# Optimization experiments

Measured on AMD Instinct MI355X. Metric: run time of the kernel, lower is better.

## Reference

```python
"""One inference step of a hybrid decoder trunk (DEPTH layers) for a prompt group and a sample group that share the same weights.

Each layer has two sub-layers, each with sandwich RMSNorm and adaLN (shift/scale/gate) from a per-sequence conditioning vector c:
  1) a parallel head-group token mixer. ONE combined input projection W_in: D -> [u_A | v_A | B | C | h] (5*1024 columns).
     Group A (8 heads x 128) is a chunked gMLP spatial-gating unit: u * (tril(W_s[head]) v_norm + b[head]) over chunks of 128 positions.
     Group B (8 channel groups x 128) is a short gated convolution: B * causal_dwconv3(C * h).
     Each group's output is RMSNormed with its own gain, the two are concatenated and passed through ONE output projection W_out.
  2) a gated ConvFFN: up-projection -> causal depthwise conv (width 3) -> silu(gate) * value -> down-projection.

Inputs:
  x_prompt (BATCH, SEQ, D_MODEL), x_sample (DEC_BATCH, DEC_SEQ, D_MODEL)
  state_conv_mix (DEC_BATCH, DEPTH, 2, W_B)        last 2 rows of the conv input C*h per layer
  state_conv_ffn (DEC_BATCH, DEPTH, 2, 2*D_FF)     last 2 up-projected rows per layer
  c_prompt (BATCH, D_MODEL), c_sample (DEC_BATCH, D_MODEL), then weights stacked over DEPTH.
Returns the tuple
  (y_prompt (BATCH, SEQ, D_MODEL),
   y_sample (DEC_BATCH, DEC_SEQ, D_MODEL),
   new_conv_mix_prompt (BATCH, DEPTH, 2, W_B),
   new_conv_mix_sample (DEC_BATCH, DEPTH, 2, W_B),
   new_conv_ffn_prompt (BATCH, DEPTH, 2, 2*D_FF),
   new_conv_ffn_sample (DEC_BATCH, DEPTH, 2, 2*D_FF),
   chunk_v_prompt (BATCH, DEPTH, rows of last open chunk, W_A),
   chunk_v_sample (DEC_BATCH, DEPTH, rows of last open chunk, W_A)).
The chunk mixer takes no state input: the sample tokens start a new 128-aligned chunk at position PAST_LEN.
"""
import jax, jax.numpy as jnp
from jax import lax

D_MODEL = 2048
BATCH = 4
SEQ = 2048
DEPTH = 4
DEC_BATCH = 128
DEC_SEQ = 8

CHUNK = 128
N_HEADS_A = 8
HEAD_DIM_A = 128
W_A = N_HEADS_A * HEAD_DIM_A
W_B = D_MODEL - W_A
CONV_W = 3
D_FF = 5632
N_MOD = 6
IN_COLS = 2 * W_A + 3 * W_B
EPS = 1e-6


def rmsnorm(x, g):
    xf = x.astype(jnp.float32)
    y = xf * lax.rsqrt(jnp.mean(xf * xf, axis=-1, keepdims=True) + EPS)
    return (y * g.astype(jnp.float32)).astype(x.dtype)


def causal_conv3(x, past, w, b=None):
    """Depthwise causal conv of width 3 over positions.
    x: (B, T, C), past: (B, 2, C) previous inputs, w: (3, C).
    y[t] = w0*x[t-2] + w1*x[t-1] + w2*x[t] (+ b). Returns y and the last 2 input rows."""
    xp = jnp.concatenate([past.astype(x.dtype), x], axis=1)
    y = w[0] * xp[:, :-2] + w[1] * xp[:, 1:-1] + w[2] * xp[:, 2:]
    if b is not None:
        y = y + b
    return y, xp[:, -(CONV_W - 1):]


def chunk_spatial_gate(z, g_v, w_s, b_s):
    """gMLP spatial gating per head over 128-position chunks aligned with the segment start.
    z: (B, T, 2*W_A) = gelu(channel projection); w_s: (N_HEADS_A, CHUNK, CHUNK); b_s: (N_HEADS_A, CHUNK).
    out[t] = u[t] * (sum_{s<=t in chunk} W_s[t,s] v_norm[s] + b[t]).
    Returns out (B, T, W_A) and v_norm rows of the last (open) chunk."""
    bsz, t_len, _ = z.shape
    u, v = z[..., :W_A], z[..., W_A:]
    v = rmsnorm(v, g_v)
    blk = CHUNK if t_len >= CHUNK else t_len
    n_c = -(-t_len // blk)
    t_pad = n_c * blk
    vp = jnp.pad(v, ((0, 0), (0, t_pad - t_len), (0, 0)))
    vp = vp.reshape(bsz, n_c, blk, N_HEADS_A, HEAD_DIM_A)
    mask = jnp.tril(jnp.ones((blk, blk), dtype=bool))
    w = jnp.where(mask[None], w_s[:, :blk, :blk], jnp.zeros((), w_s.dtype))
    mixed = jnp.einsum('hts,bnshd->bnthd', w, vp)
    mixed = mixed + jnp.transpose(b_s[:, :blk])[None, None, :, :, None]
    mixed = mixed.reshape(bsz, t_pad, W_A)[:, :t_len]
    start = ((t_len - 1) // CHUNK) * CHUNK
    return u * mixed, v[:, start:]


def layer(x, c, past_mix, past_ffn, w_ada, b_ada, g_pre_mix, g_post_mix, g_pre_ffn, g_post_ffn,
          w_in, g_v, w_spatial, b_spatial, w_conv_mix, g_out_a, g_out_b, w_out,
          w_up, w_conv_ffn, b_conv_ffn, w_down):
    mod = jax.nn.silu(c) @ w_ada + b_ada
    sh1, sc1, gt1, sh2, sc2, gt2 = jnp.split(mod[:, None, :], N_MOD, axis=-1)

    h = rmsnorm(x, g_pre_mix) * (1 + sc1) + sh1
    proj = h @ w_in
    z_a = proj[..., :2 * W_A]
    gate_b = proj[..., 2 * W_A:2 * W_A + W_B]
    gate_c = proj[..., 2 * W_A + W_B:2 * W_A + 2 * W_B]
    h_b = proj[..., 2 * W_A + 2 * W_B:]
    out_a, v_rows = chunk_spatial_gate(jax.nn.gelu(z_a), g_v, w_spatial, b_spatial)
    conv_out, new_mix = causal_conv3(gate_c * h_b, past_mix, w_conv_mix)
    out_b = gate_b * conv_out
    merged = jnp.concatenate([rmsnorm(out_a, g_out_a), rmsnorm(out_b, g_out_b)], axis=-1) @ w_out
    x = x + gt1 * rmsnorm(merged, g_post_mix)

    h = rmsnorm(x, g_pre_ffn) * (1 + sc2) + sh2
    up = h @ w_up
    up_c, new_ffn = causal_conv3(up, past_ffn, w_conv_ffn, b_conv_ffn)
    ff = (jax.nn.silu(up_c[..., :D_FF]) * up_c[..., D_FF:]) @ w_down
    x = x + gt2 * rmsnorm(ff, g_post_ffn)
    return x, new_mix, new_ffn, v_rows


def run_trunk(x, c, past_mix, past_ffn, w_ada, b_ada, g_pre_mix, g_post_mix, g_pre_ffn, g_post_ffn,
              w_in, g_v, w_spatial, b_spatial, w_conv_mix, g_out_a, g_out_b, w_out,
              w_up, w_conv_ffn, b_conv_ffn, w_down):
    """past_mix: (B, DEPTH, 2, W_B), past_ffn: (B, DEPTH, 2, 2*D_FF)."""
    mixes, ffns, vrows = [], [], []
    for l in range(DEPTH):
        x, nm, nf, vr = layer(x, c, past_mix[:, l], past_ffn[:, l], w_ada[l], b_ada[l],
                              g_pre_mix[l], g_post_mix[l], g_pre_ffn[l], g_post_ffn[l],
                              w_in[l], g_v[l], w_spatial[l], b_spatial[l], w_conv_mix[l],
                              g_out_a[l], g_out_b[l], w_out[l],
                              w_up[l], w_conv_ffn[l], b_conv_ffn[l], w_down[l])
        mixes.append(nm)
        ffns.append(nf)
        vrows.append(vr)
    return x, jnp.stack(mixes, axis=1), jnp.stack(ffns, axis=1), jnp.stack(vrows, axis=1)


def setup_inputs(seed: int = 0) -> dict:
    key = jax.random.key(seed)
    ks = jax.random.split(key, 26)
    f32 = jnp.float32
    nrm = lambda k, shape, s: jax.random.normal(k, shape, f32) * s
    gain = lambda k, shape: 1.0 + 0.05 * jax.random.normal(k, shape, f32)
    return {
        "x_prompt": nrm(ks[0], (BATCH, SEQ, D_MODEL), 1.0),
        "x_sample": nrm(ks[1], (DEC_BATCH, DEC_SEQ, D_MODEL), 1.0),
        "state_conv_mix": nrm(ks[2], (DEC_BATCH, DEPTH, CONV_W - 1, W_B), 1.0),
        "state_conv_ffn": nrm(ks[3], (DEC_BATCH, DEPTH, CONV_W - 1, 2 * D_FF), 1.0),
        "c_prompt": nrm(ks[4], (BATCH, D_MODEL), 1.0),
        "c_sample": nrm(ks[5], (DEC_BATCH, D_MODEL), 1.0),
        "w_ada": nrm(ks[6], (DEPTH, D_MODEL, N_MOD * D_MODEL), 0.5 * D_MODEL ** -0.5),
        "b_ada": nrm(ks[7], (DEPTH, N_MOD * D_MODEL), 0.02),
        "g_pre_mix": gain(ks[8], (DEPTH, D_MODEL)),
        "g_post_mix": gain(ks[9], (DEPTH, D_MODEL)),
        "g_pre_ffn": gain(ks[10], (DEPTH, D_MODEL)),
        "g_post_ffn": gain(ks[11], (DEPTH, D_MODEL)),
        "w_in": nrm(ks[12], (DEPTH, D_MODEL, IN_COLS), D_MODEL ** -0.5),
        "g_v": gain(ks[13], (DEPTH, W_A)),
        "w_spatial": nrm(ks[14], (DEPTH, N_HEADS_A, CHUNK, CHUNK), 0.5 * CHUNK ** -0.5),
        "b_spatial": 1.0 + nrm(ks[15], (DEPTH, N_HEADS_A, CHUNK), 0.02),
        "w_conv_mix": nrm(ks[16], (DEPTH, CONV_W, W_B), CONV_W ** -0.5),
        "g_out_a": gain(ks[17], (DEPTH, W_A)),
        "g_out_b": gain(ks[18], (DEPTH, W_B)),
        "w_out": nrm(ks[19], (DEPTH, W_A + W_B, D_MODEL), (W_A + W_B) ** -0.5),
        "w_up": nrm(ks[20], (DEPTH, D_MODEL, 2 * D_FF), D_MODEL ** -0.5),
        "w_conv_ffn": nrm(ks[21], (DEPTH, CONV_W, 2 * D_FF), CONV_W ** -0.5),
        "b_conv_ffn": nrm(ks[22], (DEPTH, 2 * D_FF), 0.02),
        "w_down": nrm(ks[23], (DEPTH, D_FF, D_MODEL), D_FF ** -0.5),
    }


def reference(x_prompt, x_sample, state_conv_mix, state_conv_ffn, c_prompt, c_sample,
              w_ada, b_ada, g_pre_mix, g_post_mix, g_pre_ffn, g_post_ffn,
              w_in, g_v, w_spatial, b_spatial, w_conv_mix, g_out_a, g_out_b, w_out,
              w_up, w_conv_ffn, b_conv_ffn, w_down):
    weights = (w_ada, b_ada, g_pre_mix, g_post_mix, g_pre_ffn, g_post_ffn,
               w_in, g_v, w_spatial, b_spatial, w_conv_mix, g_out_a, g_out_b, w_out,
               w_up, w_conv_ffn, b_conv_ffn, w_down)
    bp = x_prompt.shape[0]
    zero_mix = jnp.zeros((bp, DEPTH, CONV_W - 1, W_B), x_prompt.dtype)
    zero_ffn = jnp.zeros((bp, DEPTH, CONV_W - 1, 2 * D_FF), x_prompt.dtype)
    y_prompt, mix_p, ffn_p, vrows_p = run_trunk(x_prompt, c_prompt, zero_mix, zero_ffn, *weights)
    y_sample, mix_s, ffn_s, vrows_s = run_trunk(x_sample, c_sample, state_conv_mix, state_conv_ffn, *weights)
    return (y_prompt, y_sample, mix_p, mix_s, ffn_p, ffn_s, vrows_p, vrows_s)
```

## Files before the change

kernel.hip:

```cpp
#include <hip/hip_runtime.h>
#include <cstdio>
#include <cstdint>
#ifndef MK_PER_PHASE
#define MK_PER_PHASE 0
#endif
#ifndef REP_GEMM
#define REP_GEMM 1
#endif
#ifndef REP_PRO
#define REP_PRO 1
#endif
#ifndef REP_MIX
#define REP_MIX 1
#endif
#ifndef REP_CONV
#define REP_CONV 1
#endif
#ifndef REP_ROW
#define REP_ROW 1
#endif
#ifndef REP_BAR
#define REP_BAR 1
#endif
#define GG0(...) for (int _r = 0; _r < REP_GEMM; ++_r) { __VA_ARGS__ }
// ... 208 lines not shown
            PG8_WAIT_V(6); PG8_BAR; PG8_MMA(1, 1, At, B1); PG8_BAR;
            PG8_LDB(B0, 1, 0); PG8_SCHED; PG8_LDA(At, 1, 0); PG8_STAGE(PG8_SA(0, 1), a2 + hstep, voffA);
            PG8_WAIT_L(8); PG8_BAR; PG8_WAIT_L(0); PG8_MMA(0, 0, At, B0); PG8_BAR; PG8_SCHED;
            PG8_LDB(B1, 1, 1); PG8_STAGE(PG8_SB(1, 0), b3, voffB);
            PG8_BAR; PG8_WAIT_L(0); PG8_MMA(0, 1, At, B1); PG8_BAR;
            PG8_LDA(At, 1, 1); PG8_STAGE(PG8_SA(1, 0), a3, voffA);
            PG8_BAR; PG8_WAIT_L(0); PG8_MMA(1, 0, At, B0); PG8_BAR; PG8_SCHED;
            PG8_STAGE(PG8_SB(1, 1), b3 + hstep, voffB);
            PG8_WAIT_V(6); PG8_BAR; PG8_MMA(1, 1, At, B1); PG8_BAR;
            }
        }
        if constexpr (ALIGN_EPI) { if (wr == 0) PG8_BAR; }
        if constexpr (!Epi::AFTER_DRAIN) { E(acc, cur, wr, wc, fr, fq); S.done(cur); }
        if (!has_next) break;
#pragma unroll
        for (int a = 0; a < 2; ++a)
#pragma unroll
            for (int b = 0; b < 2; ++b)
#pragma unroll
                for (int m = 0; m < 4; ++m)
#pragma unroll
                    for (int n = 0; n < 2; ++n) acc[a][b][m][n] = (f32x4){0.f, 0.f, 0.f, 0.f};
        cur = nxt; cA = nA; cB = nB; ++ui;
        if constexpr (ALIGN_EPI) { if (wr == 1) PG8_BAR; }
    }
    PG8_WAIT_V(0);
    if constexpr (!ALIGN_EPI) { if (wr == 0) PG8_BAR; }
    PG8_BAR;
    if constexpr (Epi::AFTER_DRAIN) { E.fused(acc, cur, wr, wc, fr, fq, lds, wid, lane); S.done(cur); }
#undef PG8_SA
#undef PG8_SB
#undef PG8_STAGE
#undef PG8_LDA
#undef PG8_LDB
#undef PG8_MMA
#undef PG8_WAIT_V
#undef PG8_WAIT_L
#undef PG8_BAR
#undef PG8_SCHED
}
}

constexpr int DM = 2048, NP = 4, TP = 2048, NL = 4, NS = 128, TS = 8;
constexpr int MP = NP * TP, MS = NS * TS, M = MP + MS;
constexpr int WA = 1024, WB = 1024, INC = 5120, FF = 5632, FF2 = 2 * FF, NMOD = 6 * DM, NMODALL = NL * NMOD;
constexpr int NSEQ = NP + NS;
constexpr float EPS = 1e-6f;
constexpr size_t O_YP = 0, O_YS = O_YP + (size_t)MP * DM, O_MIXP = O_YS + (size_t)MS * DM, O_MIXS = O_MIXP + (size_t)NP * NL * 2 * WB,
                 O_FFNP = O_MIXS + (size_t)NS * NL * 2 * WB, O_FFNS = O_FFNP + (size_t)NP * NL * 2 * FF2, O_CVP = O_FFNS + (size_t)NS * NL * 2 * FF2,
                 O_CVS = O_CVP + (size_t)NP * NL * 128 * WA, O_END = O_CVS + (size_t)NS * NL * TS * WA;
static_assert(O_END == 38141952, "output size");
constexpr size_t MiB = 1u << 20;
constexpr size_t WS_CTL = 0, CTL_ZERO_BYTES = 1 * MiB;
constexpr size_t WS_SC = 1 * MiB;
constexpr size_t WS_MOD = 2 * MiB;
constexpr size_t WS_WIN = 50 * MiB, WS_WOUT = 130 * MiB, WS_WUP = 162 * MiB, WS_WDN = 338 * MiB, WS_WADA = 426 * MiB;
constexpr size_t WS_X = 618 * MiB, WS_H = 690 * MiB, WS_PROJ = 726 * MiB, WS_MRG = 816 * MiB, WS_YB = 852 * MiB, WS_UP = 924 * MiB, WS_ACT = 1122 * MiB, WS_PART = 1221 * MiB, WS_END = 1285 * MiB;
static_assert(WS_MOD + (size_t)256 * NMODALL * 4 <= WS_WIN && WS_WIN + (size_t)NL * INC * DM * 2 <= WS_WOUT && WS_WOUT + (size_t)NL * DM * DM * 2 <= WS_WUP &&
              WS_WUP + (size_t)NL * FF2 * DM * 2 <= WS_WDN && WS_WDN + (size_t)NL * DM * FF * 2 <= WS_WADA && WS_WADA + (size_t)NMODALL * DM * 2 <= WS_X &&
              WS_X + (size_t)M * DM * 4 <= WS_H && WS_H + (size_t)M * DM * 2 <= WS_PROJ && WS_PROJ + (size_t)M * INC * 2 <= WS_MRG && WS_MRG + (size_t)M * DM * 2 <= WS_YB &&
              WS_YB + (size_t)M * DM * 2 <= WS_UP && WS_UP + (size_t)M * FF2 * 2 <= WS_ACT && WS_ACT + (size_t)M * FF * 2 <= WS_PART && WS_PART + (size_t)8 * MS * DM * 4 <= WS_END, "d_ws map");
constexpr int CW_BAR = 4096;
constexpr int RING_BYTES = 131072;
constexpr int MISC_OFF = RING_BYTES;
constexpr int TAB_OFF = RING_BYTES + 1024;
constexpr int LDS_BYTES = 147456;
constexpr int NWAVES = 8, NTHREADS = 512;
constexpr int NPHASES = 3 + 8 * NL;

#define GAS __attribute__((address_space(1)))
#define LAS __attribute__((address_space(3)))
typedef unsigned short bf16;
typedef unsigned v4u __attribute__((ext_vector_type(4)));
typedef unsigned v2u __attribute__((ext_vector_type(2)));
typedef float f32x4 __attribute__((ext_vector_type(4)));
typedef short bf16x8 __attribute__((ext_vector_type(8)));
typedef short s16x4 __attribute__((ext_vector_type(4)));
typedef GAS unsigned gu32;
#define RLX_AGENT __ATOMIC_RELAXED, __HIP_MEMORY_SCOPE_AGENT
#define LDS_WAIT() asm volatile("s_waitcnt lgkmcnt(0)" ::: "memory")
#define VM_WAIT() asm volatile("s_waitcnt vmcnt(0)" ::: "memory")
__device__ __forceinline__ unsigned pk2(float lo, float hi) { return pg8::cvt_pk_bf16(lo, hi); }
__device__ __forceinline__ float bflo(unsigned w) { return __builtin_bit_cast(float, w << 16); }
__device__ __forceinline__ float bfhi(unsigned w) { return __builtin_bit_cast(float, w & 0xffff0000u); }
__device__ __forceinline__ void unpack8(const v4u w, float (&f)[8]) { f[0] = bflo(w.x); f[1] = bfhi(w.x); f[2] = bflo(w.y); f[3] = bfhi(w.y); f[4] = bflo(w.z); f[5] = bfhi(w.z); f[6] = bflo(w.w); f[7] = bfhi(w.w); }
__device__ __forceinline__ v4u pack8(const float (&f)[8]) { v4u w; w.x = pk2(f[0], f[1]); w.y = pk2(f[2], f[3]); w.z = pk2(f[4], f[5]); w.w = pk2(f[6], f[7]); return w; }
__device__ __forceinline__ float wave_sum(float v) {
#pragma unroll
    for (int o = 1; o < 64; o <<= 1) v += __shfl_xor(v, o);
    return v;
}
__device__ __forceinline__ float silu_f(float x) { return x * __builtin_amdgcn_rcpf(1.0f + __builtin_amdgcn_exp2f(-1.4426950409f * x)); }

#define XB_TMO      128
#define XB_XCNT(j)  (256  + 64 * (j))
#define XB_XSUB(j)  (1280 + 64 * (j))
#define XB_XGEN(j)  (2304 + 64 * (j))
#define XB_TOP      3328
#define XB_TOPGEN   3392
#define XCD_BAR_WORDS 3456
#define XB_SPIN_CAP (1u << 18)

__device__ __forceinline__ unsigned xb_ld(unsigned* p)              { return __hip_atomic_load(p, __ATOMIC_RELAXED, __HIP_MEMORY_SCOPE_AGENT); }
__device__ __forceinline__ unsigned xb_add(unsigned* p, unsigned v) { return __hip_atomic_fetch_add(p, v, __ATOMIC_RELAXED, __HIP_MEMORY_SCOPE_AGENT); }
__device__ __forceinline__ unsigned xb_xcc_id() { return (unsigned)__builtin_amdgcn_s_getreg((3 << 11) | 20) & 0xFu; }
#define XB_SPIN(cond, bar) do { unsigned _sp = 0; while (cond) { __builtin_amdgcn_s_sleep(1); \
    if ((++_sp & 255u) == 0u) { if (xb_ld(&(bar)[XB_TMO])) break; if (_sp > XB_SPIN_CAP) { atomicAdd(&(bar)[XB_TMO], 1u); break; } } } } while (0)

struct XcdBarrier {
    unsigned* bar; unsigned x;
    volatile LAS unsigned* st;
};

__device__ __forceinline__ XcdBarrier xcd_barrier_post(unsigned* bar, volatile LAS unsigned* st) {
    XcdBarrier b; b.bar = bar; b.x = xb_xcc_id(); b.st = st;
    if (threadIdx.x == 0) (void)xb_add(&bar[XB_XCNT(b.x)], 1u);
    return b;
}
__device__ __forceinline__ void xcd_barrier_complete(unsigned* bar, unsigned x, unsigned& nloc, unsigned& nx) {
    const unsigned G = gridDim.x * gridDim.y * gridDim.z;
    unsigned sum, cnt, mine, sp = 0u;
    for (;;) {
        sum = 0u; cnt = 0u; mine = 0u;
#pragma unroll
        for (unsigned j = 0; j < 16; ++j) { const unsigned c = xb_ld(&bar[XB_XCNT(j)]); sum += c; cnt += (c > 0u) ? 1u : 0u; mine = (j == x) ? c : mine; }
        if (sum == G) break;
        __builtin_amdgcn_s_sleep(1);
        if ((++sp & 255u) == 0u) { if (xb_ld(&bar[XB_TMO])) break; if (sp > XB_SPIN_CAP) { atomicAdd(&bar[XB_TMO], 1u); break; } }
    }
    nloc = mine > 0u ? mine : 1u; nx = cnt > 0u ? cnt : 1u;
}

__device__ __forceinline__ void xcd_barrier(const XcdBarrier& b) {
    asm volatile("s_waitcnt vmcnt(0)" ::: "memory");
    __syncthreads();
    if (threadIdx.x == 0) {
        unsigned* bar = b.bar;
        __builtin_amdgcn_s_waitcnt(0);
        unsigned nloc = b.st[0], nx = b.st[1];
        if (nloc == 0u) { xcd_barrier_complete(bar, b.x, nloc, nx); b.st[0] = nloc; b.st[1] = nx; }
        const unsigned old = xb_add(&bar[XB_XSUB(b.x)], 1u);
        const unsigned gen = old / nloc;
        if (old + 1u == (gen + 1u) * nloc) {
            __builtin_amdgcn_fence(__ATOMIC_RELEASE, "agent");
            asm volatile("s_waitcnt vmcnt(0)" ::: "memory");
            const unsigned og = xb_add(&bar[XB_TOP], 1u);
            const unsigned tg = og / nx;
            if (og + 1u == (tg + 1u) * nx) xb_add(&bar[XB_TOPGEN], 1u);
            else XB_SPIN(xb_ld(&bar[XB_TOPGEN]) == tg, bar);
            __builtin_amdgcn_fence(__ATOMIC_ACQUIRE, "agent");
            xb_add(&bar[XB_XGEN(b.x)], 1u);
            asm volatile("s_waitcnt vmcnt(0)" ::: "memory");
        } else {
            XB_SPIN(xb_ld(&bar[XB_XGEN(b.x)]) == gen, bar);
            __builtin_amdgcn_fence(__ATOMIC_ACQUIRE, "agent");
            asm volatile("s_waitcnt vmcnt(0)" ::: "memory");
        }
    }
    __syncthreads();
}


struct Ctx {
    LAS unsigned char* lds;
    int tid, lane, wave, G, bid;
};
__device__ __forceinline__ unsigned long long karg_u64(int byte_off) {
    unsigned long long p; const unsigned long long ka = (unsigned long long)__builtin_amdgcn_kernarg_segment_ptr();
    asm volatile("s_load_dwordx2 %0, %1, %2\n\ts_waitcnt lgkmcnt(0)" : "=s"(p) : "s"(ka), "i"(byte_off) : "memory");
    return p;
}
__device__ __forceinline__ const float* karg(int k) { return (const float*)(const GAS float*)karg_u64(8 * k); }
__device__ __forceinline__ unsigned char* kws() { return (unsigned char*)(GAS unsigned char*)karg_u64(200); }
__device__ __forceinline__ float* kout() { return (float*)(GAS float*)karg_u64(192); }
__device__ __forceinline__ int opqv(int v) { asm volatile("" : "+v"(v)); return v; }
__device__ __forceinline__ int seq_of(int m) { return m < MP ? (m >> 11) : NP + ((m - MP) >> 3); }

__device__ __forceinline__ void p0_transpose_item(const float* W, int K, int N, bf16* WT, LAS float* T, int item, int lane) {
    const int nblk = N >> 6, kb = item / nblk, nb = item - kb * nblk;
    const float* src = W + (size_t)(64 * kb + (lane >> 4)) * N + 64 * nb + 4 * (lane & 15);
    f32x4 v[16];
#pragma unroll
    for (int i = 0; i < 16; ++i) v[i] = __builtin_nontemporal_load((const f32x4*)(src + (size_t)(4 * i) * N));
#pragma unroll
    for (int i = 0; i < 16; ++i) { const int k = 4 * i + (lane >> 4); *(LAS f32x4*)(T + k * 64 + ((4 * (lane & 15)) ^ (((k >> 3) & 7) << 2))) = v[i]; }
    LDS_WAIT(); asm volatile("" ::: "memory");
    const int c = lane & 7, nn = lane >> 3;
    bf16* dst = WT + (size_t)(64 * nb + nn) * K + 64 * kb + 8 * c;
#pragma unroll
    for (int ps = 0; ps < 8; ++ps) {
        const LAS float* t = T + (8 * c) * 64 + ((8 * ps + nn) ^ (c << 2));
        v4u o; o.x = pk2(t[0 * 64], t[1 * 64]); o.y = pk2(t[2 * 64], t[3 * 64]); o.z = pk2(t[4 * 64], t[5 * 64]); o.w = pk2(t[6 * 64], t[7 * 64]);
        *(v4u*)(dst + (size_t)(8 * ps) * K) = o;
    }
    LDS_WAIT(); asm volatile("" ::: "memory");
}
__device__ __forceinline__ void p0a_prologue(Ctx& F) {
    unsigned char* const ws = kws();
    const int lane = opqv(F.lane);
    const int gw = F.bid * NWAVES + F.wave, NGW = F.G * NWAVES;
    LAS float* T = (LAS float*)(F.lds + F.wave * 16384);
    constexpr int I_IN = (DM / 64) * (INC / 64), I_OUT = (DM / 64) * (DM / 64), I_UP = (DM / 64) * (FF2 / 64), I_DN = (FF / 64) * (DM / 64), I_ADA = (DM / 64) * (NMOD / 64);
    constexpr int I_LAYER = I_IN + I_OUT + I_UP + I_DN + I_ADA;
    for (int it = gw; it < NL * I_LAYER; it += NGW) {
        const int l = it / I_LAYER; int r = it - l * I_LAYER;
        const float* W; bf16* WT; int K, N;
        if (r < I_IN)                      { W = karg(12) + (size_t)l * DM * INC;  WT = ((bf16*)(ws + WS_WIN))  + (size_t)l * INC * DM;  K = DM; N = INC; }
        else if ((r -= I_IN) < I_OUT)      { W = karg(19) + (size_t)l * DM * DM;   WT = ((bf16*)(ws + WS_WOUT)) + (size_t)l * DM * DM;   K = DM; N = DM; }
        else if ((r -= I_OUT) < I_UP)      { W = karg(20) + (size_t)l * DM * FF2;  WT = ((bf16*)(ws + WS_WUP))  + (size_t)l * FF2 * DM;  K = DM; N = FF2; }
        else if ((r -= I_UP) < I_DN)       { W = karg(23) + (size_t)l * FF * DM;   WT = ((bf16*)(ws + WS_WDN))  + (size_t)l * DM * FF;   K = FF; N = DM; }
        else { r -= I_DN;                    W = karg(6)  + (size_t)l * DM * NMOD; WT = ((bf16*)(ws + WS_WADA)) + (size_t)l * NMOD * DM; K = DM; N = NMOD; }
        p0_transpose_item(W, K, N, WT, T, r, lane);
    }
    for (int r = gw; r < 256; r += NGW) {
        v2u* o = (v2u*)(((bf16*)(ws + WS_SC)) + (size_t)r * DM) + lane;
        if (r < NSEQ) { const f32x4* c = (const f32x4*)(r < NP ? karg(4) + (size_t)r * DM : karg(5) + (size_t)(r - NP) * DM) + lane;
#pragma unroll
            for (int j = 0; j < 8; ++j) { const f32x4 v = c[64 * j]; v2u w; w.x = pk2(silu_f(v.x), silu_f(v.y)); w.y = pk2(silu_f(v.z), silu_f(v.w)); o[64 * j] = w; } }
        else {
#pragma unroll
            for (int j = 0; j < 8; ++j) o[64 * j] = (v2u){0u, 0u}; }
    }
}
__device__ __forceinline__ const float* x_in_row(const Ctx& F, int m) { return m < MP ? karg(0) + (size_t)m * DM : karg(1) + (size_t)(m - MP) * DM; }
__device__ __forceinline__ void norm_mod_store(const f32x4 (&x)[8], const float* g, const float* sc, const float* sh, bf16* hrow, int lane) {
    float ss = 0.f;
#pragma unroll
    for (int j = 0; j < 8; ++j) ss += (x[j].x * x[j].x + x[j].y * x[j].y) + (x[j].z * x[j].z + x[j].w * x[j].w);
    const float rs = __builtin_amdgcn_rsqf(wave_sum(ss) * (1.0f / DM) + EPS);
    v2u* o = (v2u*)hrow + lane;
#pragma unroll
    for (int j = 0; j < 8; ++j) { const f32x4 gv = ((const f32x4*)g)[lane + 64 * j], sv = ((const f32x4*)sc)[lane + 64 * j], hv = ((const f32x4*)sh)[lane + 64 * j];
        const f32x4 h = x[j] * rs * gv * (sv + 1.0f) + hv; v2u w; w.x = pk2(h.x, h.y); w.y = pk2(h.z, h.w); o[64 * j] = w; }
}
__device__ __forceinline__ void p0c_h0(Ctx& F) {
    unsigned char* const ws = kws();
    const int lane = opqv(F.lane);
    const int gw = F.bid * NWAVES + F.wave, NGW = F.G * NWAVES;
    for (int m = gw; m < M; m += NGW) {
        const float* mod = ((float*)(ws + WS_MOD)) + (size_t)seq_of(m) * NMODALL;
        const f32x4* xr = (const f32x4*)x_in_row(F, m) + lane; f32x4 x[8];
#pragma unroll
        for (int j = 0; j < 8; ++j) x[j] = xr[64 * j];
        norm_mod_store(x, karg(8), mod + DM, mod, ((bf16*)(ws + WS_H)) + (size_t)m * DM, lane);
    }
}
template <bool MID> __device__ __forceinline__ void row_finish(f32x4 (&x)[8], const f32x4 (&y)[8], int m, int l, bool fin, const float* gpost, const float* gpre, unsigned char* ws, float* out, int lane) {
    const float* mod = ((float*)(ws + WS_MOD)) + (size_t)seq_of(m) * NMODALL + (size_t)l * NMOD;
    const float* gt = mod + (MID ? 2 : 5) * DM;
    const float* sc = MID ? mod + 4 * DM : mod + NMOD + DM;
    const float* sh = MID ? mod + 3 * DM : mod + NMOD;
    float ss = 0.f;
#pragma unroll
    for (int j = 0; j < 8; ++j) ss += (y[j].x * y[j].x + y[j].y * y[j].y) + (y[j].z * y[j].z + y[j].w * y[j].w);
    const float rs = __builtin_amdgcn_rsqf(wave_sum(ss) * (1.0f / DM) + EPS);
#pragma unroll
    for (int j = 0; j < 8; ++j) { const f32x4 gp = ((const f32x4*)gpost)[lane + 64 * j], gv = ((const f32x4*)gt)[lane + 64 * j]; x[j] = x[j] + gv * (y[j] * rs * gp); }
    if (fin) { f32x4* o = (f32x4*)(out + (size_t)m * DM) + lane;
#pragma unroll
        for (int j = 0; j < 8; ++j) o[64 * j] = x[j]; }
    else { f32x4* o = (f32x4*)(((float*)(ws + WS_X)) + (size_t)m * DM) + lane;
#pragma unroll
        for (int j = 0; j < 8; ++j) o[64 * j] = x[j];
        norm_mod_store(x, gpre, sc, sh, ((bf16*)(ws + WS_H)) + (size_t)m * DM, lane); }
}
template <bool MID> __device__ __forceinline__ void row_update(Ctx& F, int l) {
    unsigned char* const ws = kws();
    float* const out = kout();
    const int lane = opqv(F.lane);
    const int gw = F.bid * NWAVES + F.wave, NGW = F.G * NWAVES;
    const bool fin = !MID && (l == NL - 1);
    const float* gpost = (MID ? karg(9) : karg(11)) + (size_t)l * DM;
    const float* gpre = MID ? karg(10) + (size_t)l * DM : karg(8) + (size_t)(l + 1 < NL ? l + 1 : l) * DM;
    for (int ms = NGW - 1 - gw; ms < MS; ms += NGW) {
        const int m = MP + ms;
        const f32x4* xr = (const f32x4*)((MID && l == 0) ? x_in_row(F, m) : ((float*)(ws + WS_X)) + (size_t)m * DM) + lane;
        const f32x4* pr = (const f32x4*)(((float*)(ws + WS_PART)) + (size_t)ms * DM) + lane;
        f32x4 y[8], x[8];
#pragma unroll
        for (int j = 0; j < 8; ++j) { x[j] = xr[64 * j]; y[j] = pr[64 * j]; }
#pragma unroll
        for (int ks = 1; ks < 8; ++ks) {
#pragma unroll
            for (int j = 0; j < 8; ++j) y[j] = y[j] + pr[(size_t)ks * (MS * DM / 4) + 64 * j]; }
        row_finish<MID>(x, y, m, l, fin, gpost, gpre, ws, out, lane);
    }
    for (int m0 = gw; m0 < MP; m0 += 2 * NGW) {
        const int m1 = m0 + NGW; const bool two = m1 < MP;
        const int m1c = two ? m1 : m0;
        const f32x4* xr0 = (const f32x4*)((MID && l == 0) ? x_in_row(F, m0) : ((float*)(ws + WS_X)) + (size_t)m0 * DM) + lane;
        const f32x4* xr1 = (const f32x4*)((MID && l == 0) ? x_in_row(F, m1c) : ((float*)(ws + WS_X)) + (size_t)m1c * DM) + lane;
        const v2u* yr0 = (const v2u*)(((bf16*)(ws + WS_YB)) + (size_t)m0 * DM) + lane;
        const v2u* yr1 = (const v2u*)(((bf16*)(ws + WS_YB)) + (size_t)m1c * DM) + lane;
        f32x4 x0[8], x1[8], y0[8], y1[8]; v2u yb0[8], yb1[8];
#pragma unroll
        for (int j = 0; j < 8; ++j) { yb0[j] = yr0[64 * j]; yb1[j] = yr1[64 * j]; x0[j] = xr0[64 * j]; x1[j] = xr1[64 * j]; }
#pragma unroll
        for (int j = 0; j < 8; ++j) { y0[j] = (f32x4){bflo(yb0[j].x), bfhi(yb0[j].x), bflo(yb0[j].y), bfhi(yb0[j].y)}; y1[j] = (f32x4){bflo(yb1[j].x), bfhi(yb1[j].x), bflo(yb1[j].y), bfhi(yb1[j].y)}; }
        row_finish<MID>(x0, y0, m0, l, fin, gpost, gpre, ws, out, lane);
        if (two) row_finish<MID>(x1, y1, m1, l, fin, gpost, gpre, ws, out, lane);
    }
}
__device__ __forceinline__ s16x4 lds_tr16(LAS unsigned char* p) { return __builtin_bit_cast(s16x4, __builtin_amdgcn_ds_read_tr16_b64_v4i16((LAS s16x4*)p)); }
__device__ __forceinline__ void mixer_a_unit(Ctx& F, int l, int u) {
    unsigned char* const ws = kws();
    float* const out = kout();
    const int lane = opqv(F.lane), h = F.wave;
    const bool samp = u >= 64;
    const int bsel = u >> 4, ci = u & 15;
    const int m0 = samp ? MP + (u - 64) * 128 : bsel * TP + ci * 128;
    const bf16* P = ((bf16*)(ws + WS_PROJ)) + (size_t)m0 * INC;
    LAS float* R = (LAS float*)(F.lds + TAB_OFF);
    LAS float* SSQ = R + 128;
    __syncthreads();
    {
        const float* gv = karg(13) + (size_t)l * WA;
        const bool wr_rows = samp || ci == 15;
        for (int i = 0; i < 16; ++i) {
            const int s = 16 * h + i;
            const bf16* vr = P + (size_t)s * INC + WA;
            const v4u a = *(const v4u*)(vr + 8 * lane), b = *(const v4u*)(vr + 512 + 8 * lane);
            float fa[8], fb[8]; unpack8(a, fa); unpack8(b, fb);
            float ss = 0.f;
#pragma unroll
            for (int j = 0; j < 8; ++j) ss += fa[j] * fa[j] + fb[j] * fb[j];
            const float r = __builtin_amdgcn_rsqf(wave_sum(ss) * (1.0f / WA) + EPS);
            if (lane == 0) R[s] = r;
            if (wr_rows) {
                float* o = samp ? out + O_CVS + ((size_t)(((u - 64) * 16 + (s >> 3)) * NL + l) * TS + (s & 7)) * WA
                                : out + O_CVP + ((size_t)(bsel * NL + l) * 128 + s) * WA;
                const f32x4 g0 = *(const f32x4*)(gv + 8 * lane), g1 = *(const f32x4*)(gv + 8 * lane + 4), g2 = *(const f32x4*)(gv + 512 + 8 * lane), g3 = *(const f32x4*)(gv + 512 + 8 * lane + 4);
                *(f32x4*)(o + 8 * lane) = (f32x4){fa[0], fa[1], fa[2], fa[3]} * r * g0; *(f32x4*)(o + 8 * lane + 4) = (f32x4){fa[4], fa[5], fa[6], fa[7]} * r * g1;
                *(f32x4*)(o + 512 + 8 * lane) = (f32x4){fb[0], fb[1], fb[2], fb[3]} * r * g2; *(f32x4*)(o + 512 + 8 * lane + 4) = (f32x4){fb[4], fb[5], fb[6], fb[7]} * r * g3;
            }
        }
    }
    __syncthreads();
    LAS unsigned char* vt = F.lds + h * 16384;
    const float* Wsp = karg(14) + ((size_t)l * 8 + h) * 128 * 128;
    const float* bsp = karg(15) + (size_t)(l * 8 + h) * 128;
    const float* gvh = karg(13) + (size_t)l * WA + 128 * h;
    const float* gah = karg(17) + (size_t)l * WA + 128 * h;
    const int g = lane >> 4, i16 = lane & 15, q = i16 >> 2, p = i16 & 3;
#pragma unroll 1
    for (int dh = 0; dh < 2; ++dh) {
#pragma unroll
        for (int it = 0; it < 16; ++it) { const int s = it * 8 + (lane >> 3);
            const v4u x = *(const v4u*)(P + (size_t)s * INC + WA + 128 * h + 64 * dh + 8 * (lane & 7));
            *(LAS v4u*)(vt + s * 128 + (lane & 7) * 16) = x; }
        LDS_WAIT(); asm volatile("" ::: "memory");
        bf16x8 vf[4][4];
#pragma unroll
        for (int ks = 0; ks < 4; ++ks)
#pragma unroll
            for (int nt = 0; nt < 4; ++nt) { LAS unsigned char* a = vt + (32 * ks + 8 * g + q) * 128 + (16 * nt + 4 * p) * 2;
                const s16x4 lo = lds_tr16(a), hi = lds_tr16(a + 4 * 128);
                vf[ks][nt] = (bf16x8){lo[0], lo[1], lo[2], lo[3], hi[0], hi[1], hi[2], hi[3]}; }
#pragma unroll 1
        for (int tm = 0; tm < 8; ++tm) {
            const int t = 16 * tm + i16;
            const int tl = samp ? (t & 7) : t;
            const int nks = (tm >> 1) + 1;
            f32x4 acc[4];
#pragma unroll
            for (int nt = 0; nt < 4; ++nt) acc[nt] = (f32x4){0.f, 0.f, 0.f, 0.f};
#pragma unroll
            for (int ks = 0; ks < 4; ++ks) {
                if (ks < nks) {
                    const int s0 = 32 * ks + 8 * g;
                    const int sl0 = samp ? 0 : s0;
                    const bool blk = samp ? ((s0 >> 3) == (t >> 3)) : true;
                    const float* wp = Wsp + (size_t)tl * 128 + sl0;
                    const f32x4 w0 = *(const f32x4*)wp, w1 = *(const f32x4*)(wp + 4);
                    float w[8] = {w0.x, w0.y, w0.z, w0.w, w1.x, w1.y, w1.z, w1.w};
                    const f32x4 r0 = *(const LAS f32x4*)(R + s0), r1 = *(const LAS f32x4*)(R + s0 + 4);
                    const float rr[8] = {r0.x, r0.y, r0.z, r0.w, r1.x, r1.y, r1.z, r1.w};
#pragma unroll
                    for (int j = 0; j < 8; ++j) w[j] = (blk && (sl0 + j <= tl)) ? w[j] * rr[j] : 0.f;
                    v4u ww; ww.x = pk2(w[0], w[1]); ww.y = pk2(w[2], w[3]); ww.z = pk2(w[4], w[5]); ww.w = pk2(w[6], w[7]);
                    const bf16x8 wf = __builtin_bit_cast(bf16x8, ww);
#pragma unroll
                    for (int nt = 0; nt < 4; ++nt) acc[nt] = __builtin_amdgcn_mfma_f32_16x16x32_bf16(vf[ks][nt], wf, acc[nt], 0, 0, 0);
                }
            }
            const float bias = bsp[tl];
            const size_t m = (size_t)m0 + t;
            float ss = 0.f;
#pragma unroll
            for (int nt = 0; nt < 4; ++nt) {
                const int d = 64 * dh + 16 * nt + 4 * g;
                const v2u uw = *(const v2u*)(P + (size_t)t * INC + 128 * h + d);
                const f32x4 uu = (f32x4){bflo(uw.x), bfhi(uw.x), bflo(uw.y), bfhi(uw.y)};
                const f32x4 gv4 = *(const f32x4*)(gvh + d), ga4 = *(const f32x4*)(gah + d);
                const f32x4 o = uu * (acc[nt] * gv4 + bias);
                ss += (o.x * o.x + o.y * o.y) + (o.z * o.z + o.w * o.w);
                const f32x4 og = o * ga4; v2u w2; w2.x = pk2(og.x, og.y); w2.y = pk2(og.z, og.w);
                *(v2u*)(((bf16*)(ws + WS_MRG)) + m * DM + 128 * h + d) = w2;
            }
            ss += __shfl_xor(ss, 16); ss += __shfl_xor(ss, 32);
            if (g == 0) SSQ[(t * 8 + h) * 2 + dh] = ss;
        }
        LDS_WAIT(); asm volatile("" ::: "memory");
    }
    __syncthreads();
    for (int i = 0; i < 16; ++i) {
        const int s = 16 * h + i;
        const LAS f32x4* qq = (const LAS f32x4*)(SSQ + s * 16); const f32x4 q0 = qq[0], q1 = qq[1], q2 = qq[2], q3 = qq[3];
        const float tot = (((q0.x + q0.y) + (q0.z + q0.w)) + ((q1.x + q1.y) + (q1.z + q1.w))) + (((q2.x + q2.y) + (q2.z + q2.w)) + ((q3.x + q3.y) + (q3.z + q3.w)));
        const float ra = __builtin_amdgcn_rsqf(tot * (1.0f / WA) + EPS);
        bf16* row = ((bf16*)(ws + WS_MRG)) + ((size_t)m0 + s) * DM;
        float fa[8], fb[8]; unpack8(*(const v4u*)(row + 8 * lane), fa); unpack8(*(const v4u*)(row + 512 + 8 * lane), fb);
#pragma unroll
        for (int j = 0; j < 8; ++j) { fa[j] *= ra; fb[j] *= ra; }
        *(v4u*)(row + 8 * lane) = pack8(fa); *(v4u*)(row + 512 + 8 * lane) = pack8(fb);
    }
}
__device__ __forceinline__ void load16f(const float* p, int lane, float (&f)[16]) {
    const f32x4 a = *(const f32x4*)(p + 8 * lane), b = *(const f32x4*)(p + 8 * lane + 4), c = *(const f32x4*)(p + 512 + 8 * lane), d = *(const f32x4*)(p + 512 + 8 * lane + 4);
    f[0] = a.x; f[1] = a.y; f[2] = a.z; f[3] = a.w; f[4] = b.x; f[5] = b.y; f[6] = b.z; f[7] = b.w; f[8] = c.x; f[9] = c.y; f[10] = c.z; f[11] = c.w; f[12] = d.x; f[13] = d.y; f[14] = d.z; f[15] = d.w;
}
__device__ __forceinline__ void load16b(const bf16* p, int lane, float (&f)[16]) {
    float a[8], b[8]; unpack8(*(const v4u*)(p + 8 * lane), a); unpack8(*(const v4u*)(p + 512 + 8 * lane), b);
#pragma unroll
    for (int j = 0; j < 8; ++j) { f[j] = a[j]; f[8 + j] = b[j]; }
}
__device__ __forceinline__ void store16f(float* p, int lane, const float (&f)[16]) {
    *(f32x4*)(p + 8 * lane) = (f32x4){f[0], f[1], f[2], f[3]}; *(f32x4*)(p + 8 * lane + 4) = (f32x4){f[4], f[5], f[6], f[7]};
    *(f32x4*)(p + 512 + 8 * lane) = (f32x4){f[8], f[9], f[10], f[11]}; *(f32x4*)(p + 512 + 8 * lane + 4) = (f32x4){f[12], f[13], f[14], f[15]};
}
__device__ __forceinline__ void mixer_b_item(Ctx& F, int l, int seg) {
    unsigned char* const ws = kws();
    float* const out = kout();
    const int lane = opqv(F.lane);
    const int m0 = seg * 8;
    const bool samp = m0 >= MP;
    const int b = samp ? (m0 - MP) >> 3 : m0 >> 11, t0 = samp ? 0 : (m0 & (TP - 1));
    float w0[16], w1[16], w2[16], gb[16], p2[16], p1[16];
    load16f(karg(16) + (size_t)l * 3 * WB, lane, w0); load16f(karg(16) + (size_t)l * 3 * WB + WB, lane, w1); load16f(karg(16) + (size_t)l * 3 * WB + 2 * WB, lane, w2);
    load16f(karg(18) + (size_t)l * WB, lane, gb);
    if (samp) { const float* st = karg(2) + (size_t)(b * NL + l) * 2 * WB; load16f(st, lane, p2); load16f(st + WB, lane, p1); }
    else if (t0 == 0) {
#pragma unroll
        for (int j = 0; j < 16; ++j) { p2[j] = 0.f; p1[j] = 0.f; } }
    else { float a[16], c[16];
        load16b(((bf16*)(ws + WS_PROJ)) + (size_t)(m0 - 2) * INC + 3072, lane, a); load16b(((bf16*)(ws + WS_PROJ)) + (size_t)(m0 - 2) * INC + 4096, lane, c);
#pragma unroll
        for (int j = 0; j < 16; ++j) p2[j] = a[j] * c[j];
        load16b(((bf16*)(ws + WS_PROJ)) + (size_t)(m0 - 1) * INC + 3072, lane, a); load16b(((bf16*)(ws + WS_PROJ)) + (size_t)(m0 - 1) * INC + 4096, lane, c);
#pragma unroll
        for (int j = 0; j < 16; ++j) p1[j] = a[j] * c[j]; }
    const bool tail = samp || (t0 + 8 == TP);
    float* omix = (samp ? out + O_MIXS : out + O_MIXP) + (size_t)(b * NL + l) * 2 * WB;
#pragma unroll
    for (int r = 0; r < 8; ++r) {
        const bf16* pr = ((bf16*)(ws + WS_PROJ)) + (size_t)(m0 + r) * INC;
        float gbv[16], gc[16], hb[16], cin[16], ob[16];
        load16b(pr + 2048, lane, gbv); load16b(pr + 3072, lane, gc); load16b(pr + 4096, lane, hb);
        float ss = 0.f;
#pragma unroll
        for (int j = 0; j < 16; ++j) { cin[j] = gc[j] * hb[j]; ob[j] = gbv[j] * (w0[j] * p2[j] + w1[j] * p1[j] + w2[j] * cin[j]); ss += ob[j] * ob[j]; }
        const float rb = __builtin_amdgcn_rsqf(wave_sum(ss) * (1.0f / WB) + EPS);
        float oa[8], oc[8];
#pragma unroll
        for (int j = 0; j < 8; ++j) { oa[j] = ob[j] * rb * gb[j]; oc[j] = ob[8 + j] * rb * gb[8 + j]; }
        bf16* mr = ((bf16*)(ws + WS_MRG)) + (size_t)(m0 + r) * DM + WA;
        *(v4u*)(mr + 8 * lane) = pack8(oa); *(v4u*)(mr + 512 + 8 * lane) = pack8(oc);
        if (tail && r >= 6) store16f(omix + (size_t)(r - 6) * WB, lane, cin);
#pragma unroll
        for (int j = 0; j < 16; ++j) { p2[j] = p1[j]; p1[j] = cin[j]; }
    }
}
__device__ __forceinline__ void p2_mixer(Ctx& F, int l) {
    constexpr int NA = 72, NBB = (M / 8) / NWAVES;
    for (int u = F.bid; u < NA + NBB; u += F.G) {
        if (u < NA) { MA(mixer_a_unit(F, l, u)); }
        else { MB(mixer_b_item(F, l, (u - NA) * NWAVES + F.wave)); }
    }
}
__device__ __forceinline__ void conv_ffn_item(Ctx& F, int l, int item) {
    unsigned char* const ws = kws();
    float* const out = kout();
    const int lane = opqv(F.lane);
    const int seg = item / 11, cc = item - seg * 11;
    const bool samp = seg >= 512;
    const int b = samp ? seg - 512 : seg >> 7, t0 = samp ? 0 : (seg & 127) * 16, nrows = samp ? 8 : 16;
    const int m0 = samp ? MP + b * 8 : seg * 16;
    const int jg = cc * 512 + 8 * lane, jv = FF + jg;
    const float* wc = karg(21) + (size_t)l * 3 * FF2; const float* bc = karg(22) + (size_t)l * FF2;
    float w0g[8], w1g[8], w2g[8], bg[8], w0v[8], w1v[8], w2v[8], bv[8], g2[8], g1[8], v2[8], v1[8];
#define LD8F(dst, ptr) do { const f32x4 _a = *(const f32x4*)(ptr), _b = *(const f32x4*)((ptr) + 4); dst[0] = _a.x; dst[1] = _a.y; dst[2] = _a.z; dst[3] = _a.w; dst[4] = _b.x; dst[5] = _b.y; dst[6] = _b.z; dst[7] = _b.w; } while (0)
    LD8F(w0g, wc + jg); LD8F(w1g, wc + FF2 + jg); LD8F(w2g, wc + 2 * FF2 + jg); LD8F(bg, bc + jg);
    LD8F(w0v, wc + jv); LD8F(w1v, wc + FF2 + jv); LD8F(w2v, wc + 2 * FF2 + jv); LD8F(bv, bc + jv);
    if (samp) { const float* st = karg(3) + (size_t)(b * NL + l) * 2 * FF2; LD8F(g2, st + jg); LD8F(v2, st + jv); LD8F(g1, st + FF2 + jg); LD8F(v1, st + FF2 + jv); }
    else if (t0 == 0) {
#pragma unroll
        for (int j = 0; j < 8; ++j) { g2[j] = 0.f; g1[j] = 0.f; v2[j] = 0.f; v1[j] = 0.f; } }
    else { unpack8(*(const v4u*)(((bf16*)(ws + WS_UP)) + (size_t)(m0 - 2) * FF2 + jg), g2); unpack8(*(const v4u*)(((bf16*)(ws + WS_UP)) + (size_t)(m0 - 2) * FF2 + jv), v2);
           unpack8(*(const v4u*)(((bf16*)(ws + WS_UP)) + (size_t)(m0 - 1) * FF2 + jg), g1); unpack8(*(const v4u*)(((bf16*)(ws + WS_UP)) + (size_t)(m0 - 1) * FF2 + jv), v1); }
    const bool tail = samp || (t0 + 16 == TP);
    float* offn = (samp ? out + O_FFNS : out + O_FFNP) + (size_t)(b * NL + l) * 2 * FF2;
#pragma unroll 8
    for (int r = 0; r < nrows; ++r) {
        float xg[8], xv[8], a[8];
        unpack8(*(const v4u*)(((bf16*)(ws + WS_UP)) + (size_t)(m0 + r) * FF2 + jg), xg); unpack8(*(const v4u*)(((bf16*)(ws + WS_UP)) + (size_t)(m0 + r) * FF2 + jv), xv);
#pragma unroll
        for (int j = 0; j < 8; ++j) { const float G = w0g[j] * g2[j] + w1g[j] * g1[j] + w2g[j] * xg[j] + bg[j], V = w0v[j] * v2[j] + w1v[j] * v1[j] + w2v[j] * xv[j] + bv[j]; a[j] = silu_f(G) * V; }
        *(v4u*)(((bf16*)(ws + WS_ACT)) + (size_t)(m0 + r) * FF + jg) = pack8(a);
        if (tail && r >= nrows - 2) { float* o = offn + (size_t)(r - (nrows - 2)) * FF2;
            *(f32x4*)(o + jg) = (f32x4){xg[0], xg[1], xg[2], xg[3]}; *(f32x4*)(o + jg + 4) = (f32x4){xg[4], xg[5], xg[6], xg[7]};
            *(f32x4*)(o + jv) = (f32x4){xv[0], xv[1], xv[2], xv[3]}; *(f32x4*)(o + jv + 4) = (f32x4){xv[4], xv[5], xv[6], xv[7]}; }
#pragma unroll
        for (int j = 0; j < 8; ++j) { g2[j] = g1[j]; g1[j] = xg[j]; v2[j] = v1[j]; v1[j] = xv[j]; }
    }
#undef LD8F
}
__device__ __forceinline__ void p6_conv_ffn(Ctx& F, int l) {
    const int gw = F.bid * NWAVES + F.wave, NGW = F.G * NWAVES;
    constexpr int NITEMS = (512 + NS) * 11;
    for (int it = gw; it < NITEMS; it += NGW) conv_ffn_item(F, l, it);
}

__device__ __forceinline__ int opq(int v) { asm volatile("" : "+s"(v)); return v; }
struct Args { const float* in[24]; float* out; unsigned char* ws; int ph_lo, ph_hi; };
__global__ void __launch_bounds__(NTHREADS, 2) fwd(Args args) {
    extern __shared__ __attribute__((aligned(16))) unsigned char lds_raw[];
    Ctx F;
    F.lds = (LAS unsigned char*)lds_raw;
    volatile LAS unsigned* MISC = (volatile LAS unsigned*)(F.lds + MISC_OFF);
    F.tid = threadIdx.x; F.lane = F.tid & 63; F.wave = __builtin_amdgcn_readfirstlane(F.tid >> 6);
    F.G = gridDim.x; F.bid = blockIdx.x;
    gu32* ctl = (gu32*)(args.ws + WS_CTL);
    for (int u = F.tid; u < (LDS_BYTES - MISC_OFF) / 4; u += NTHREADS) ((LAS unsigned*)(F.lds + MISC_OFF))[u] = 0u;
    __syncthreads();
#if MK_PER_PHASE
#define SEAM(k) do { } while (0)
#else
    XcdBarrier bar = xcd_barrier_post((unsigned*)(ctl + CW_BAR), MISC + 8);
#define SEAM(k) do { if (lo <= (k) && (k) + 1 < hi) { for (int _r = 0; _r < REP_BAR; ++_r) xcd_barrier(bar); } } while (0)
#endif
    const int lo = args.ph_lo, hi = args.ph_hi;
#define IN(k) (lo <= (k) && (k) < hi)
    if (IN(0)) { T0(p0a_prologue(F)); }
    SEAM(0);
    if (IN(1)) {
        pg8::Gemm g{((bf16*)(kws() + WS_SC)), ((bf16*)(kws() + WS_WADA)), 256, NMODALL, DM}; pg8::StaticOrder S; S.init(256, NMODALL, DM, F.G, opq(F.bid));
        pg8::EpiF32 E{((float*)(kws() + WS_MOD)), NMODALL, karg(7), nullptr};
        GG0(pg8::gemm_phase<pg8::EpiF32, pg8::StaticOrder, true, true>(F.lds, g, S, E);)
    }
    SEAM(1);
    if (IN(2)) { T1(p0c_h0(F)); }
    SEAM(2);
#pragma unroll 1
    for (int l = 0; l < NL; ++l) {
        const int pb = 3 + 8 * l;
        if (IN(pb + 0)) {
            pg8::Gemm g{((bf16*)(kws() + WS_H)), ((bf16*)(kws() + WS_WIN)) + (size_t)l * INC * DM, M, INC, DM}; pg8::StaticOrder S; S.init(M, INC, DM, F.G, opq(F.bid));
            pg8::EpiBf16G E{((bf16*)(kws() + WS_PROJ)), INC, 8};
            GG1(pg8::gemm_phase<pg8::EpiBf16G, pg8::StaticOrder, true, true>(F.lds, g, S, E);)
        }
        SEAM(pb + 0);
        if (IN(pb + 1)) { T2(p2_mixer(F, l)); }
        SEAM(pb + 1);
        if (IN(pb + 2)) {
            pg8::Gemm g{((bf16*)(kws() + WS_MRG)), ((bf16*)(kws() + WS_WOUT)) + (size_t)l * DM * DM, M, DM, DM}; pg8::SplitOrder S; S.init(DM, F.G, opq(F.bid));
            pg8::EpiY E{((bf16*)(kws() + WS_YB)), ((float*)(kws() + WS_PART)), DM};
            GG2(pg8::gemm_phase<pg8::EpiY, pg8::SplitOrder, true, true>(F.lds, g, S, E);)
        }
        SEAM(pb + 2);
        if (IN(pb + 3)) { T3(row_update<true>(F, l)); }
        SEAM(pb + 3);
        if (IN(pb + 4)) {
            pg8::Gemm g{((bf16*)(kws() + WS_H)), ((bf16*)(kws() + WS_WUP)) + (size_t)l * FF2 * DM, M, FF2, DM}; pg8::StaticOrder S; S.init(M, FF2, DM, F.G, opq(F.bid));
            pg8::EpiBf16G E{((bf16*)(kws() + WS_UP)), FF2, 0};
            GG3(pg8::gemm_phase<pg8::EpiBf16G, pg8::StaticOrder, true, true>(F.lds, g, S, E);)
        }
        SEAM(pb + 4);
        if (IN(pb + 5)) { T4(p6_conv_ffn(F, l)); }
        SEAM(pb + 5);
        if (IN(pb + 6)) {
            pg8::Gemm g{((bf16*)(kws() + WS_ACT)), ((bf16*)(kws() + WS_WDN)) + (size_t)l * DM * FF, M, DM, FF}; pg8::SplitOrder S; S.init(FF, F.G, opq(F.bid));
            pg8::EpiY E{((bf16*)(kws() + WS_YB)), ((float*)(kws() + WS_PART)), DM};
            GG4(pg8::gemm_phase<pg8::EpiY, pg8::SplitOrder, true, true>(F.lds, g, S, E);)
        }
        SEAM(pb + 6);
        if (IN(pb + 7)) { T5(row_update<false>(F, l)); }
        SEAM(pb + 7);
    }
#undef IN
#undef SEAM
}

extern "C" void kernel_launch(void* const* d_in, const int* in_sizes, int n_in, void* d_out, int out_size, void* d_ws, size_t ws_size, hipStream_t stream) {
    static int grid = 0;
    if (grid == 0) {
        if (n_in != 24 || in_sizes[0] != MP * DM || (size_t)out_size != O_END || ws_size < WS_END) {
            fprintf(stderr, "kernel_launch: unexpected shapes (n_in %d, in0 %d, out %d, ws %zu); nothing launched\n", n_in, n_in > 0 ? in_sizes[0] : -1, out_size, ws_size); grid = -1; return; }
        int dev = 0, cus = 0, per_cu = 0;
        if (hipGetDevice(&dev) != hipSuccess || hipDeviceGetAttribute(&cus, hipDeviceAttributeMultiprocessorCount, dev) != hipSuccess) { grid = -1; return; }
        if (hipFuncSetAttribute((const void*)fwd, hipFuncAttributeMaxDynamicSharedMemorySize, LDS_BYTES) != hipSuccess) { fprintf(stderr, "kernel_launch: hipFuncSetAttribute failed\n"); grid = -1; return; }
        if (hipOccupancyMaxActiveBlocksPerMultiprocessor(&per_cu, (const void*)fwd, NTHREADS, LDS_BYTES) != hipSuccess || per_cu < 1) { fprintf(stderr, "kernel_launch: occupancy query says %d blocks per CU\n", per_cu); }
        (void)hipGetLastError();
        grid = cus;
    }
    if (grid < 0) return;
    if (hipMemsetAsync((char*)d_ws + WS_CTL, 0, CTL_ZERO_BYTES, stream) != hipSuccess) return;
    Args a{};
    for (int i = 0; i < 24; ++i) a.in[i] = (const float*)d_in[i];
    a.out = (float*)d_out; a.ws = (unsigned char*)d_ws;
#if MK_PER_PHASE
    for (int p = 0; p < NPHASES; ++p) { a.ph_lo = p; a.ph_hi = p + 1; hipLaunchKernelGGL(fwd, dim3(grid), dim3(NTHREADS), LDS_BYTES, stream, a); }
#else
    a.ph_lo = 0; a.ph_hi = NPHASES;
    hipLaunchKernelGGL(fwd, dim3(grid), dim3(NTHREADS), LDS_BYTES, stream, a);
#endif
    const hipError_t le = hipPeekAtLastError();
    if (le != hipSuccess) fprintf(stderr, "kernel_launch: launch failed: %s\n", hipGetErrorName(le));
}
```

Baseline: 4.858 ms.

## Split mixer-A chunk units into two row halves and batch mixer-B items per block

Each mixer-A chunk unit is split into two work units by output-row half. The second half recomputes the row norms for the first 64 positions, since the causal lower-triangular mix needs them, and loads only the V rows it requires. Global loads are batched into register arrays before use, to overlap memory latency in the norm, LDS staging and final rescale loops. Mixer-B work is regrouped so each block unit processes two items per wave, which keeps the total unit count balanced for the persistent grid. This gives more parallel units for load balance at the cost of some redundant norm and V-load work and higher register pressure.

```diff
diff --git a/kernel.hip b/kernel.hip
--- a/kernel.hip
+++ b/kernel.hip
@@ -534,10 +534,11 @@
     }
 }
 __device__ __forceinline__ s16x4 lds_tr16(LAS unsigned char* p) { return __builtin_bit_cast(s16x4, __builtin_amdgcn_ds_read_tr16_b64_v4i16((LAS s16x4*)p)); }
-__device__ __forceinline__ void mixer_a_unit(Ctx& F, int l, int u) {
+__device__ __forceinline__ void mixer_a_unit(Ctx& F, int l, int ua) {
     unsigned char* const ws = kws();
     float* const out = kout();
     const int lane = opqv(F.lane), h = F.wave;
+    const int u = ua >> 1, th = ua & 1;
     const bool samp = u >= 64;
     const int bsel = u >> 4, ci = u & 15;
     const int m0 = samp ? MP + (u - 64) * 128 : bsel * TP + ci * 128;
@@ -548,22 +549,27 @@
     {
         const float* gv = karg(13) + (size_t)l * WA;
         const bool wr_rows = samp || ci == 15;
-        for (int i = 0; i < 16; ++i) {
-            const int s = 16 * h + i;
-            const bf16* vr = P + (size_t)s * INC + WA;
-            const v4u a = *(const v4u*)(vr + 8 * lane), b = *(const v4u*)(vr + 512 + 8 * lane);
-            float fa[8], fb[8]; unpack8(a, fa); unpack8(b, fb);
-            float ss = 0.f;
-#pragma unroll
-            for (int j = 0; j < 8; ++j) ss += fa[j] * fa[j] + fb[j] * fb[j];
-            const float r = __builtin_amdgcn_rsqf(wave_sum(ss) * (1.0f / WA) + EPS);
-            if (lane == 0) R[s] = r;
-            if (wr_rows) {
-                float* o = samp ? out + O_CVS + ((size_t)(((u - 64) * 16 + (s >> 3)) * NL + l) * TS + (s & 7)) * WA
-                                : out + O_CVP + ((size_t)(bsel * NL + l) * 128 + s) * WA;
-                const f32x4 g0 = *(const f32x4*)(gv + 8 * lane), g1 = *(const f32x4*)(gv + 8 * lane + 4), g2 = *(const f32x4*)(gv + 512 + 8 * lane), g3 = *(const f32x4*)(gv + 512 + 8 * lane + 4);
-                *(f32x4*)(o + 8 * lane) = (f32x4){fa[0], fa[1], fa[2], fa[3]} * r * g0; *(f32x4*)(o + 8 * lane + 4) = (f32x4){fa[4], fa[5], fa[6], fa[7]} * r * g1;
-                *(f32x4*)(o + 512 + 8 * lane) = (f32x4){fb[0], fb[1], fb[2], fb[3]} * r * g2; *(f32x4*)(o + 512 + 8 * lane + 4) = (f32x4){fb[4], fb[5], fb[6], fb[7]} * r * g3;
+#pragma unroll 1
+        for (int bt = 0; bt <= th; ++bt) {
+            v4u va[8], vb[8];
+#pragma unroll
+            for (int i = 0; i < 8; ++i) { const bf16* vr = P + (size_t)(64 * bt + 8 * h + i) * INC + WA; va[i] = *(const v4u*)(vr + 8 * lane); vb[i] = *(const v4u*)(vr + 512 + 8 * lane); }
+#pragma unroll
+            for (int i = 0; i < 8; ++i) {
+                const int s = 64 * bt + 8 * h + i;
+                float fa[8], fb[8]; unpack8(va[i], fa); unpack8(vb[i], fb);
+                float ss = 0.f;
+#pragma unroll
+                for (int j = 0; j < 8; ++j) ss += fa[j] * fa[j] + fb[j] * fb[j];
+                const float r = __builtin_amdgcn_rsqf(wave_sum(ss) * (1.0f / WA) + EPS);
+                if (lane == 0) R[s] = r;
+                if (wr_rows && bt == th) {
+                    float* o = samp ? out + O_CVS + ((size_t)(((u - 64) * 16 + (s >> 3)) * NL + l) * TS + (s & 7)) * WA
+                                    : out + O_CVP + ((size_t)(bsel * NL + l) * 128 + s) * WA;
+                    const f32x4 g0 = *(const f32x4*)(gv + 8 * lane), g1 = *(const f32x4*)(gv + 8 * lane + 4), g2 = *(const f32x4*)(gv + 512 + 8 * lane), g3 = *(const f32x4*)(gv + 512 + 8 * lane + 4);
+                    *(f32x4*)(o + 8 * lane) = (f32x4){fa[0], fa[1], fa[2], fa[3]} * r * g0; *(f32x4*)(o + 8 * lane + 4) = (f32x4){fa[4], fa[5], fa[6], fa[7]} * r * g1;
+                    *(f32x4*)(o + 512 + 8 * lane) = (f32x4){fb[0], fb[1], fb[2], fb[3]} * r * g2; *(f32x4*)(o + 512 + 8 * lane + 4) = (f32x4){fb[4], fb[5], fb[6], fb[7]} * r * g3;
+                }
             }
         }
     }
@@ -576,10 +582,13 @@
     const int g = lane >> 4, i16 = lane & 15, q = i16 >> 2, p = i16 & 3;
 #pragma unroll 1
     for (int dh = 0; dh < 2; ++dh) {
-#pragma unroll
-        for (int it = 0; it < 16; ++it) { const int s = it * 8 + (lane >> 3);
-            const v4u x = *(const v4u*)(P + (size_t)s * INC + WA + 128 * h + 64 * dh + 8 * (lane & 7));
-            *(LAS v4u*)(vt + s * 128 + (lane & 7) * 16) = x; }
+        {
+            v4u x[16];
+#pragma unroll
+            for (int it = 0; it < 16; ++it) { const int s = it * 8 + (lane >> 3); if (it < 8 * (th + 1)) x[it] = *(const v4u*)(P + (size_t)s * INC + WA + 128 * h + 64 * dh + 8 * (lane & 7)); }
+#pragma unroll
+            for (int it = 0; it < 16; ++it) { const int s = it * 8 + (lane >> 3); if (it < 8 * (th + 1)) *(LAS v4u*)(vt + s * 128 + (lane & 7) * 16) = x[it]; }
+        }
         LDS_WAIT(); asm volatile("" ::: "memory");
         bf16x8 vf[4][4];
 #pragma unroll
@@ -588,8 +597,8 @@
             for (int nt = 0; nt < 4; ++nt) { LAS unsigned char* a = vt + (32 * ks + 8 * g + q) * 128 + (16 * nt + 4 * p) * 2;
                 const s16x4 lo = lds_tr16(a), hi = lds_tr16(a + 4 * 128);
                 vf[ks][nt] = (bf16x8){lo[0], lo[1], lo[2], lo[3], hi[0], hi[1], hi[2], hi[3]}; }
-#pragma unroll 1
-        for (int tm = 0; tm < 8; ++tm) {
+#pragma unroll 2
+        for (int tm = 4 * th; tm < 4 * th + 4; ++tm) {
             const int t = 16 * tm + i16;
             const int tl = samp ? (t & 7) : t;
             const int nks = (tm >> 1) + 1;
@@ -635,16 +644,22 @@
         LDS_WAIT(); asm volatile("" ::: "memory");
     }
     __syncthreads();
-    for (int i = 0; i < 16; ++i) {
-        const int s = 16 * h + i;
-        const LAS f32x4* qq = (const LAS f32x4*)(SSQ + s * 16); const f32x4 q0 = qq[0], q1 = qq[1], q2 = qq[2], q3 = qq[3];
-        const float tot = (((q0.x + q0.y) + (q0.z + q0.w)) + ((q1.x + q1.y) + (q1.z + q1.w))) + (((q2.x + q2.y) + (q2.z + q2.w)) + ((q3.x + q3.y) + (q3.z + q3.w)));
-        const float ra = __builtin_amdgcn_rsqf(tot * (1.0f / WA) + EPS);
-        bf16* row = ((bf16*)(ws + WS_MRG)) + ((size_t)m0 + s) * DM;
-        float fa[8], fb[8]; unpack8(*(const v4u*)(row + 8 * lane), fa); unpack8(*(const v4u*)(row + 512 + 8 * lane), fb);
-#pragma unroll
-        for (int j = 0; j < 8; ++j) { fa[j] *= ra; fb[j] *= ra; }
-        *(v4u*)(row + 8 * lane) = pack8(fa); *(v4u*)(row + 512 + 8 * lane) = pack8(fb);
+    {
+        v4u ra_[8], rb_[8];
+#pragma unroll
+        for (int i = 0; i < 8; ++i) { const bf16* row = ((bf16*)(ws + WS_MRG)) + ((size_t)m0 + 64 * th + 8 * h + i) * DM; ra_[i] = *(const v4u*)(row + 8 * lane); rb_[i] = *(const v4u*)(row + 512 + 8 * lane); }
+#pragma unroll
+        for (int i = 0; i < 8; ++i) {
+            const int s = 64 * th + 8 * h + i;
+            const LAS f32x4* qq = (const LAS f32x4*)(SSQ + s * 16); const f32x4 q0 = qq[0], q1 = qq[1], q2 = qq[2], q3 = qq[3];
+            const float tot = (((q0.x + q0.y) + (q0.z + q0.w)) + ((q1.x + q1.y) + (q1.z + q1.w))) + (((q2.x + q2.y) + (q2.z + q2.w)) + ((q3.x + q3.y) + (q3.z + q3.w)));
+            const float ra = __builtin_amdgcn_rsqf(tot * (1.0f / WA) + EPS);
+            bf16* row = ((bf16*)(ws + WS_MRG)) + ((size_t)m0 + s) * DM;
+            float fa[8], fb[8]; unpack8(ra_[i], fa); unpack8(rb_[i], fb);
+#pragma unroll
+            for (int j = 0; j < 8; ++j) { fa[j] *= ra; fb[j] *= ra; }
+            *(v4u*)(row + 8 * lane) = pack8(fa); *(v4u*)(row + 512 + 8 * lane) = pack8(fb);
+        }
     }
 }
 __device__ __forceinline__ void load16f(const float* p, int lane, float (&f)[16]) {
@@ -703,10 +718,10 @@
     }
 }
 __device__ __forceinline__ void p2_mixer(Ctx& F, int l) {
-    constexpr int NA = 72, NBB = (M / 8) / NWAVES;
+    constexpr int NA = 144, NBB = (M / 8) / (2 * NWAVES);
     for (int u = F.bid; u < NA + NBB; u += F.G) {
         if (u < NA) { MA(mixer_a_unit(F, l, u)); }
-        else { MB(mixer_b_item(F, l, (u - NA) * NWAVES + F.wave)); }
+        else { MB(mixer_b_item(F, l, ((u - NA) * NWAVES + F.wave) * 2); mixer_b_item(F, l, ((u - NA) * NWAVES + F.wave) * 2 + 1)); }
     }
 }
 __device__ __forceinline__ void conv_ffn_item(Ctx& F, int l, int item) {
```

New measurement: 4.697 ms. -3.3%, faster.
